# Kernel optimization log

Measured on AMD Instinct MI355X. Metric: run time of the kernel, lower is better.

## Reference

```python
"""Two layers of a causal hybrid decoder trunk with parallel gated token mixers.

Each layer (pre-RMSNorm, plain residual adds):
  h = RMSNorm(x)
  z = h @ W_in  -> [q | k | v | pooling channels | gate_a | gate_b]
  mixer A: causal dilated sliding-window attention, 3 head groups with
           (window, dilation) = (128,1), (512,4), (2048,16); keys gathered by
           stride; partial rotary (first quarter of head dims, theta 5e5);
           the groups' outputs are merged head-by-head with weights given by
           their softmax denominators.
  mixer B: causal multi-scale mean pooling (windows 2,4,8,16 on 4 channel
           groups, cumulative-sum form) minus the token, per-group linear map,
           per-channel scale.
  merge:   sigmoid(gate_a) * (A @ W_ya) + sigmoid(gate_b) * (B @ W_yb), then W_o.
  channel mixer: gated MLP with causal depthwise conv (width 3) on the
           up-projection before the SiLU gate.
  per-layer input: x += (p[i] @ W_ple) * sigmoid(RMSNorm(x) @ W_ple_gate).
Final RMSNorm.

Inputs: x (BATCH, SEQ, D_MODEL), p (DEPTH, BATCH, SEQ, 256), per-layer weights
stacked on a leading DEPTH axis. Output: (BATCH, SEQ, D_MODEL).
"""
import math
import jax, jax.numpy as jnp
from jax import lax

D_MODEL = 1024
BATCH = 32
SEQ = 2048
DEPTH = 2

HEAD_DIM = 128
HEADS_PER_GROUP = 4
ATTN_PATTERNS = ((128, 1), (512, 4), (2048, 16))
N_ATTN_GROUPS = len(ATTN_PATTERNS)
ATTN_WIDTH = N_ATTN_GROUPS * HEADS_PER_GROUP * HEAD_DIM
ATTN_OUT_WIDTH = HEADS_PER_GROUP * HEAD_DIM
ROPE_DIM = HEAD_DIM // 4
ROPE_THETA = 500000.0
BLOCK = 128
NEG_INF = -1e30
POOL_WINDOWS = (2, 4, 8, 16)
POOL_GROUP_WIDTH = D_MODEL // 4
POOL_WIDTH = len(POOL_WINDOWS) * POOL_GROUP_WIDTH
IN_WIDTH = 3 * ATTN_WIDTH + POOL_WIDTH + 2 * D_MODEL
D_FF = 2816
CONV_WIDTH = 3
PLE_DIM = 256
RMS_EPS = 1e-6


def rmsnorm(x, g):
    x32 = x.astype(jnp.float32)
    y = x32 * lax.rsqrt(jnp.mean(x32 * x32, axis=-1, keepdims=True) + RMS_EPS)
    return (y * g.astype(jnp.float32)).astype(x.dtype)


def partial_rotary(t, cos, sin):
    half = ROPE_DIM // 2
    t1 = t[..., :half].astype(jnp.float32)
    t2 = t[..., half:ROPE_DIM].astype(jnp.float32)
    c = cos[:, None, None, :]
    s = sin[:, None, None, :]
    rot = jnp.concatenate([t1 * c - t2 * s, t2 * c + t1 * s], axis=-1).astype(t.dtype)
    return jnp.concatenate([rot, t[..., ROPE_DIM:]], axis=-1)


def dilated_window_attention(q, k, v, window, dilation):
    """Causal attention of each query to keys at distances 0, d, 2d, ..., window.
    q, k, v: (B, S, H, hd). Positions with equal residue mod d form a
    contiguous subsequence (keys gathered by stride); in it the pattern is a
    sliding window of window // d, evaluated on banded 128-query blocks that
    see their own and the previous key block.
    Returns output (B, S, H, hd) float32 and log softmax denominator (B, S, H).
    """
    B, S, H, hd = q.shape
    span = BLOCK * dilation
    s_pad = -(-S // span) * span
    L = s_pad // dilation
    nb = L // BLOCK
    w_sub = window // dilation

    def to_blocks(t):
        t = jnp.pad(t, ((0, 0), (0, s_pad - S), (0, 0), (0, 0)))
        t = t.reshape(B, L, dilation, H, hd).transpose(0, 2, 1, 3, 4)
        return t.reshape(B, dilation, nb, BLOCK, H, hd)

    def with_prev(t):
        prev = jnp.pad(t, ((0, 0), (0, 0), (1, 0), (0, 0), (0, 0), (0, 0)))[:, :, :-1]
        return jnp.concatenate([prev, t], axis=3)

    qb = to_blocks(q)
    kk = with_prev(to_blocks(k))
    vv = with_prev(to_blocks(v))
    scores = jnp.einsum('brnqhd,brnkhd->brnhqk', qb, kk,
                        preferred_element_type=jnp.float32) * (hd ** -0.5)
    qi = jnp.arange(BLOCK)[:, None]
    ki = jnp.arange(2 * BLOCK)[None, :]
    diff = BLOCK + qi - ki
    band = (diff >= 0) & (diff <= w_sub)
    blk = jnp.arange(nb)[:, None, None]
    mask = band[None] & ((blk > 0) | (ki[None] >= BLOCK))
    scores = jnp.where(mask[None, None, :, None], scores, NEG_INF)
    lse = jax.nn.logsumexp(scores, axis=-1)
    probs = jnp.exp(scores - lse[..., None])
    out = jnp.einsum('brnhqk,brnkhd->brnqhd', probs.astype(v.dtype), vv,
                     preferred_element_type=jnp.float32)
    out = out.reshape(B, dilation, L, H, hd).transpose(0, 2, 1, 3, 4)
    out = out.reshape(B, s_pad, H, hd)[:, :S]
    lse = lse.transpose(0, 1, 2, 4, 3).reshape(B, dilation, L, H).transpose(0, 2, 1, 3)
    lse = lse.reshape(B, s_pad, H)[:, :S]
    return out, lse


def multiscale_pool_mixer(u, pool_w, pool_scale):
    """u: (B, S, POOL_WIDTH). Trailing mean over w positions (count of
    available positions near the start) minus the token, per channel group;
    then per-group linear map and per-channel scale."""
    B, S, _ = u.shape
    u32 = u.astype(jnp.float32)
    csum = jnp.cumsum(u32, axis=1)
    t = jnp.arange(S)
    groups = []
    for g, w in enumerate(POOL_WINDOWS):
        sl = slice(g * POOL_GROUP_WIDTH, (g + 1) * POOL_GROUP_WIDTH)
        cg = csum[..., sl]
        shifted = jnp.pad(cg, ((0, 0), (w, 0), (0, 0)))[:, :S]
        count = jnp.minimum(t + 1, w).astype(jnp.float32)
        groups.append((cg - shifted) / count[None, :, None] - u32[..., sl])
    pooled = jnp.stack(groups, axis=2).astype(u.dtype)
    mixed = jnp.einsum('bsgc,gcd->bsgd', pooled, pool_w).reshape(B, S, POOL_WIDTH)
    return mixed * pool_scale


def conv_gated_mlp(h, w_up, conv_w, conv_b, w_down):
    S = h.shape[1]
    u = h @ w_up
    y = conv_b
    for tap in range(CONV_WIDTH):
        shift = CONV_WIDTH - 1 - tap
        y = y + conv_w[tap] * jnp.pad(u, ((0, 0), (shift, 0), (0, 0)))[:, :S]
    gate, val = jnp.split(y, 2, axis=-1)
    return (jax.nn.silu(gate) * val) @ w_down


def setup_inputs(seed: int = 0) -> dict:
    key = jax.random.key(seed)
    ks = jax.random.split(key, 20)
    f32 = jnp.float32

    def nrm(k, shape, fan_in):
        return jax.random.normal(k, shape, f32) * (fan_in ** -0.5)

    def gain(k, shape):
        return 1.0 + 0.02 * jax.random.normal(k, shape, f32)

    return {
        'x': jax.random.normal(ks[0], (BATCH, SEQ, D_MODEL), f32),
        'p': jax.random.normal(ks[1], (DEPTH, BATCH, SEQ, PLE_DIM), f32),
        'g_mix': gain(ks[2], (DEPTH, D_MODEL)),
        'w_in': nrm(ks[3], (DEPTH, D_MODEL, IN_WIDTH), D_MODEL),
        'w_ya': nrm(ks[4], (DEPTH, ATTN_OUT_WIDTH, D_MODEL), ATTN_OUT_WIDTH),
        'w_yb': nrm(ks[5], (DEPTH, POOL_WIDTH, D_MODEL), POOL_WIDTH),
        'pool_w': nrm(ks[6], (DEPTH, len(POOL_WINDOWS), POOL_GROUP_WIDTH, POOL_GROUP_WIDTH), POOL_GROUP_WIDTH),
        'pool_scale': gain(ks[7], (DEPTH, POOL_WIDTH)),
        'w_o': nrm(ks[8], (DEPTH, D_MODEL, D_MODEL), D_MODEL),
        'g_ffn': gain(ks[9], (DEPTH, D_MODEL)),
        'w_up': nrm(ks[10], (DEPTH, D_MODEL, 2 * D_FF), D_MODEL),
        'conv_w': nrm(ks[11], (DEPTH, CONV_WIDTH, 2 * D_FF), CONV_WIDTH),
        'conv_b': 0.01 * jax.random.normal(ks[12], (DEPTH, 2 * D_FF), f32),
        'w_down': nrm(ks[13], (DEPTH, D_FF, D_MODEL), D_FF),
        'g_ple': gain(ks[14], (DEPTH, D_MODEL)),
        'w_ple': nrm(ks[15], (DEPTH, PLE_DIM, D_MODEL), PLE_DIM),
        'w_ple_gate': nrm(ks[16], (DEPTH, D_MODEL, D_MODEL), D_MODEL),
        'g_final': gain(ks[17], (D_MODEL,)),
    }


def reference(x, p, g_mix, w_in, w_ya, w_yb, pool_w, pool_scale, w_o, g_ffn,
              w_up, conv_w, conv_b, w_down, g_ple, w_ple, w_ple_gate, g_final):
    B, S, _ = x.shape
    pos = jnp.arange(S, dtype=jnp.float32)
    inv_freq = jnp.exp(jnp.arange(0, ROPE_DIM, 2, dtype=jnp.float32)
                       * (-math.log(ROPE_THETA) / ROPE_DIM))
    ang = pos[:, None] * inv_freq[None, :]
    cos, sin = jnp.cos(ang), jnp.sin(ang)
    split_at = [ATTN_WIDTH, 2 * ATTN_WIDTH, 3 * ATTN_WIDTH,
                3 * ATTN_WIDTH + POOL_WIDTH, 3 * ATTN_WIDTH + POOL_WIDTH + D_MODEL]
    head_shape = (B, S, N_ATTN_GROUPS, HEADS_PER_GROUP, HEAD_DIM)

    for i in range(DEPTH):
        h = rmsnorm(x, g_mix[i])
        z = h @ w_in[i]
        q, k, v, u_pool, gate_a, gate_b = jnp.split(z, split_at, axis=-1)
        q = partial_rotary(q.reshape(head_shape), cos, sin)
        k = partial_rotary(k.reshape(head_shape), cos, sin)
        v = v.reshape(head_shape)

        outs, lses = [], []
        for g, (window, dilation) in enumerate(ATTN_PATTERNS):
            o_g, lse_g = dilated_window_attention(q[:, :, g], k[:, :, g], v[:, :, g],
                                                  window, dilation)
            outs.append(o_g)
            lses.append(lse_g)
        weights = jax.nn.softmax(jnp.stack(lses, axis=0), axis=0)
        attn = jnp.sum(weights[..., None] * jnp.stack(outs, axis=0), axis=0)
        y_a = attn.reshape(B, S, ATTN_OUT_WIDTH).astype(x.dtype) @ w_ya[i]

        y_b = multiscale_pool_mixer(u_pool, pool_w[i], pool_scale[i]) @ w_yb[i]

        merged = jax.nn.sigmoid(gate_a) * y_a + jax.nn.sigmoid(gate_b) * y_b
        x = x + merged @ w_o[i]

        x = x + conv_gated_mlp(rmsnorm(x, g_ffn[i]), w_up[i], conv_w[i], conv_b[i], w_down[i])

        ple_gate = jax.nn.sigmoid(rmsnorm(x, g_ple[i]) @ w_ple_gate[i])
        x = x + (p[i] @ w_ple[i]) * ple_gate

    return rmsnorm(x, g_final)
```

## Files before the change

kernel.hip:

```cpp
#include <hip/hip_runtime.h>
#include <hip/hip_cooperative_groups.h>
#include <cstdio>
#include <cstdint>
#include <cmath>
namespace cg = cooperative_groups;

namespace pg8 {
#define PG8_LAS __attribute__((address_space(3)))
typedef unsigned short bf16_t;
typedef short bf16x8 __attribute__((ext_vector_type(8)));
typedef float f32x4 __attribute__((ext_vector_type(4)));
typedef unsigned u32x4 __attribute__((ext_vector_type(4)));
constexpr int BM = 256, BK = 64, HALF = 128, HTB = HALF * BK * 2  , STAGE_BYTES = 8 * HTB, NXCD = 8, WGM = 8;

__host__ __device__ __forceinline__ int lds_byte(int r, int c) { const int st = (r >> 4) * 2 + (c >> 5), rr = r & 15, cc = c & 31, ob = rr * 64 + cc * 2; return st * 1024 + (ob ^ (((ob >> 9) & 1) << 5)); }
__host__ __device__ __forceinline__ void stage_rc(int b, int& R, int& C) { const int st = b / 1024, sb = b % 1024, swz = sb ^ (((sb >> 9) & 1) << 5); R = (st >> 1) * 16 + swz / 64; C = (st & 1) * 32 + (swz % 64) / 2; }
__host__ __device__ __forceinline__ int perm32(int rho) { const int n = rho >> 4, i = rho & 15; return 8 * (i >> 2) + 4 * n + (i & 3); }

struct Unit { int pm, pn, ui; };
struct Gemm { const bf16_t* A; const bf16_t* Bt; int M, N, K; };

struct StaticOrder {
    int nM, nN, nwg, G, c, wgm;
    __host__ __device__ void init(int M, int N, int G_, int c_, int wgm_ = WGM) { nM = M / BM; nN = N / BM; nwg = nM * nN; G = G_; c = c_; wgm = wgm_; }
// ... 14 lines not shown
__device__ __forceinline__ void gemm_phase(PG8_LAS unsigned char* lds, const Gemm g, const Sched& S, const Epi& E, const int tid_in) {
    int tid_ = tid_in; asm volatile("" : "+v"(tid_));
    const int tid = tid_, wid = __builtin_amdgcn_readfirstlane(tid >> 6), lane = tid & 63, wr = wid >> 2, wc = wid & 3, fr = lane & 15, fq = lane >> 4;
    const int K = g.K, nt = K / BK;
    unsigned voffA[2], voffB[2];
#pragma unroll
    for (int i = 0; i < 2; ++i) { int R, C; stage_rc(tid * 16 + i * 8192, R, C); const int Rb = Epi::PERM ? ((R & ~31) + perm32(R & 31)) : R;
        voffA[i] = (unsigned)(R * K + C) * 2u; voffB[i] = (unsigned)(Rb * K + C) * 2u; }
    const size_t kstep = (size_t)(BK * 2);
    const size_t hstep = (size_t)HALF * K * 2;
    const size_t tstep = 2 * hstep;
    const unsigned ldsw = (unsigned)wid * 1024u;
    const int aoff = lds_byte(wr * 64 + fr, fq * 8), boff = lds_byte(wc * 32 + fr, fq * 8);
#define PG8_SA(b, h) (((b) * 2 + (h)) * HTB)
#define PG8_SB(b, h) ((4 + (b) * 2 + (h)) * HTB)
#define PG8_STAGE(bufoff, gbase, voff) do { const char* gb_ = (const char*)(gbase); asm volatile("" : "+s"(gb_));     \
        _Pragma("unroll") for (int _i = 0; _i < 2; ++_i) \
        __builtin_amdgcn_global_load_lds((const unsigned*)(gb_ + (voff)[_i]), (PG8_LAS unsigned*)(lds + (bufoff) + ldsw + _i * 8192), 16, 0, 0); } while (0)
#define PG8_LDA(dst, b, h) do { _Pragma("unroll") for (int m = 0; m < 4; ++m) _Pragma("unroll") for (int k = 0; k < 2; ++k) dst[m][k] = *(const PG8_LAS bf16x8*)(lds + PG8_SA(b, h) + aoff + m * 2048 + k * 1024); } while (0)
#define PG8_LDB(dst, b, h) do { _Pragma("unroll") for (int n = 0; n < 2; ++n) _Pragma("unroll") for (int k = 0; k < 2; ++k) dst[n][k] = *(const PG8_LAS bf16x8*)(lds + PG8_SB(b, h) + boff + n * 2048 + k * 1024); } while (0)
#define PG8_MMA(ai, bj, At, Bt) do { __builtin_amdgcn_s_setprio(1); _Pragma("unroll") for (int m = 0; m < 4; ++m) _Pragma("unroll") for (int n = 0; n < 2; ++n) _Pragma("unroll") for (int k = 0; k < 2; ++k) \
        acc[ai][bj][m][n] = __builtin_amdgcn_mfma_f32_16x16x32_bf16(Bt[n][k], At[m][k], acc[ai][bj][m][n], 0, 0, 0); __builtin_amdgcn_s_setprio(0); } while (0)
#define PG8_WAIT_V(n) asm volatile("s_waitcnt vmcnt(" #n ")" ::: "memory")
#define PG8_WAIT_VN(n) asm volatile("s_waitcnt vmcnt(%0)" :: "n"(n) : "memory")
#define PG8_WAIT_L(n) asm volatile("s_waitcnt lgkmcnt(" #n ")" ::: "memory")
#define PG8_BAR __builtin_amdgcn_s_barrier()
#define PG8_SCHED __builtin_amdgcn_sched_barrier(0)
    Unit cur, nxt; int ui = 0;
    if (!S.next(0, cur)) return;
    f32x4 acc[2][2][4][2];
#pragma unroll
    for (int a = 0; a < 2; ++a)
#pragma unroll
        for (int b = 0; b < 2; ++b)
#pragma unroll
            for (int m = 0; m < 4; ++m)
#pragma unroll
                for (int n = 0; n < 2; ++n) acc[a][b][m][n] = (f32x4){0.f, 0.f, 0.f, 0.f};
    bf16x8 At[4][2], B0[2][2], B1[2][2];
    const char* cA = (const char*)g.A + (size_t)cur.pm * tstep; const char* cB = (const char*)g.Bt + (size_t)cur.pn * tstep;
    S.a_ready(cur);
    if constexpr (SP2) {
        PG8_STAGE(PG8_SB(0, 0), cB, voffB); PG8_STAGE(PG8_SB(0, 1), cB + hstep, voffB); PG8_STAGE(PG8_SA(0, 0), cA, voffA); PG8_STAGE(PG8_SA(0, 1), cA + hstep, voffA);
        if (wr == 1) PG8_BAR;
        PG8_WAIT_V(2); PG8_BAR;
        PG8_STAGE(PG8_SB(1, 0), cB + kstep, voffB); PG8_STAGE(PG8_SA(1, 0), cA + kstep, voffA); PG8_STAGE(PG8_SB(1, 1), cB + hstep + kstep, voffB);
        PG8_WAIT_V(6); PG8_BAR;
    } else {
        PG8_STAGE(PG8_SB(0, 0), cB, voffB); PG8_STAGE(PG8_SA(0, 0), cA, voffA); PG8_STAGE(PG8_SB(0, 1), cB + hstep, voffB); PG8_STAGE(PG8_SA(0, 1), cA + hstep, voffA);
        if (wr == 1) PG8_BAR;
        PG8_WAIT_V(4); PG8_BAR;
        PG8_STAGE(PG8_SB(1, 0), cB + kstep, voffB); PG8_STAGE(PG8_SA(1, 0), cA + kstep, voffA); PG8_STAGE(PG8_SB(1, 1), cB + hstep + kstep, voffB);
        PG8_WAIT_V(6); PG8_BAR;
    }
    for (;;) {
        const bool has_next = S.next(ui + 1, nxt);
        const char* nA = has_next ? (const char*)g.A + (size_t)nxt.pm * tstep : cA; const char* nB = has_next ? (const char*)g.Bt + (size_t)nxt.pn * tstep : cB;
        for (int t = 0; t < nt; t += 2) {
            if constexpr (Epi::HOOKT >= 0) { if (t == Epi::HOOKT) E.hook(acc, cur, wr, wc, fr, fq); }
            const bool last = (t == nt - 2);
            const char* a1 = cA + (size_t)(t + 1) * kstep;
            const char* a2 = last ? nA : cA + (size_t)(t + 2) * kstep; const char* b2 = last ? nB : cB + (size_t)(t + 2) * kstep;
            const char* a3 = a2 + kstep; const char* b3 = b2 + kstep;
            if (last && has_next) S.a_ready(nxt);
            if constexpr (SP2) {
            const bool relax = (Epi::NST > 0) && (t == 0) && (ui > 0);
            PG8_LDB(B0, 0, 0); PG8_LDB(B1, 0, 1); PG8_SCHED; PG8_LDA(At, 0, 0); PG8_STAGE(PG8_SA(1, 1), a1 + hstep, voffA);
            if (relax) { PG8_WAIT_VN(8 + Epi::NST); } else { PG8_WAIT_V(8); } PG8_WAIT_L(0); PG8_BAR; PG8_MMA(0, 0, At, B0); PG8_MMA(0, 1, At, B1); PG8_BAR; PG8_SCHED;
            PG8_LDA(At, 0, 1); PG8_STAGE(PG8_SB(0, 0), b2, voffB); PG8_STAGE(PG8_SB(0, 1), b2 + hstep, voffB); PG8_STAGE(PG8_SA(0, 0), a2, voffA);
            if (relax) { PG8_WAIT_VN(8 + Epi::NST); } else { PG8_WAIT_V(8); } PG8_WAIT_L(0); PG8_BAR; PG8_MMA(1, 0, At, B0); PG8_MMA(1, 1, At, B1); PG8_BAR; PG8_SCHED;
            PG8_LDB(B0, 1, 0); PG8_LDB(B1, 1, 1); PG8_SCHED; PG8_LDA(At, 1, 0); PG8_STAGE(PG8_SA(0, 1), a2 + hstep, voffA);
            PG8_WAIT_V(8); PG8_WAIT_L(0); PG8_BAR; PG8_MMA(0, 0, At, B0); PG8_MMA(0, 1, At, B1); PG8_BAR; PG8_SCHED;
            PG8_LDA(At, 1, 1); PG8_STAGE(PG8_SB(1, 0), b3, voffB); PG8_STAGE(PG8_SB(1, 1), b3 + hstep, voffB); PG8_STAGE(PG8_SA(1, 0), a3, voffA);
            PG8_WAIT_V(8); PG8_WAIT_L(0); PG8_BAR; PG8_MMA(1, 0, At, B0); PG8_MMA(1, 1, At, B1); PG8_BAR; PG8_SCHED;
            } else {
            PG8_LDB(B0, 0, 0); PG8_SCHED; PG8_LDA(At, 0, 0); PG8_STAGE(PG8_SA(1, 1), a1 + hstep, voffA);
            PG8_WAIT_L(8); PG8_BAR; PG8_WAIT_L(0); PG8_MMA(0, 0, At, B0); PG8_BAR; PG8_SCHED;
            PG8_LDB(B1, 0, 1); PG8_STAGE(PG8_SB(0, 0), b2, voffB);
            PG8_BAR; PG8_WAIT_L(0); PG8_MMA(0, 1, At, B1); PG8_BAR;
            PG8_LDA(At, 0, 1); PG8_STAGE(PG8_SA(0, 0), a2, voffA);
            PG8_BAR; PG8_WAIT_L(0); PG8_MMA(1, 0, At, B0); PG8_BAR; PG8_SCHED;
            PG8_STAGE(PG8_SB(0, 1), b2 + hstep, voffB);
            PG8_WAIT_V(6); PG8_BAR; PG8_MMA(1, 1, At, B1); PG8_BAR;
            PG8_LDB(B0, 1, 0); PG8_SCHED; PG8_LDA(At, 1, 0); PG8_STAGE(PG8_SA(0, 1), a2 + hstep, voffA);
            PG8_WAIT_L(8); PG8_BAR; PG8_WAIT_L(0); PG8_MMA(0, 0, At, B0); PG8_BAR; PG8_SCHED;
            PG8_LDB(B1, 1, 1); PG8_STAGE(PG8_SB(1, 0), b3, voffB);
            PG8_BAR; PG8_WAIT_L(0); PG8_MMA(0, 1, At, B1); PG8_BAR;
            PG8_LDA(At, 1, 1); PG8_STAGE(PG8_SA(1, 0), a3, voffA);
            PG8_BAR; PG8_WAIT_L(0); PG8_MMA(1, 0, At, B0); PG8_BAR; PG8_SCHED;
            PG8_STAGE(PG8_SB(1, 1), b3 + hstep, voffB);
            PG8_WAIT_V(6); PG8_BAR; PG8_MMA(1, 1, At, B1); PG8_BAR;
            }
        }
// ... 2 lines not shown
        if (!has_next) break;
#pragma unroll
        for (int a = 0; a < 2; ++a)
#pragma unroll
            for (int b = 0; b < 2; ++b)
#pragma unroll
                for (int m = 0; m < 4; ++m)
#pragma unroll
                    for (int n = 0; n < 2; ++n) acc[a][b][m][n] = (f32x4){0.f, 0.f, 0.f, 0.f};
        cur = nxt; cA = nA; cB = nB; ++ui;
        if constexpr (ALIGN_EPI) { if (wr == 1) PG8_BAR; }
    }
    PG8_WAIT_V(0);
    if constexpr (!ALIGN_EPI) { if (wr == 0) PG8_BAR; }
    PG8_BAR;
    if constexpr (Epi::AFTER_DRAIN) { E.fused(acc, cur, wr, wc, fr, fq, lds, wid, lane); S.done(cur); }
#undef PG8_SA
#undef PG8_SB
#undef PG8_STAGE
#undef PG8_LDA
#undef PG8_LDB
#undef PG8_MMA
#undef PG8_WAIT_V
#undef PG8_WAIT_VN
#undef PG8_WAIT_L
#undef PG8_BAR
#undef PG8_SCHED
}
}

using pg8::bf16_t; using pg8::bf16x8; using pg8::f32x4; using pg8::u32x4; using pg8::cvt_pk_bf16;
#define LAS __attribute__((address_space(3)))
typedef short v4i16_t __attribute__((ext_vector_type(4)));
typedef unsigned u32x2 __attribute__((ext_vector_type(2)));

constexpr int DM = 1024, SEQ = 2048, BATCH = 32, MTOT = BATCH * SEQ, INW = 7680, DFF = 2816, PLED = 256, DEPTH = 2;
#ifndef MK_NCH
#define MK_NCH 2
#endif
constexpr int NCH = MK_NCH, MC = MTOT / NCH, NBC = BATCH / NCH;
constexpr float RMS_EPS = 1e-6f;
constexpr float QSCALE = 0.08838834764831845f * 1.4426950408889634f;
constexpr int NTHREADS = 512;
constexpr int RS_UNITS = 20;
constexpr int LDS_RS = 131072 + 1024;
constexpr int LDS_CW = LDS_RS + RS_UNITS * 1024;
constexpr int LDS_BYTES = LDS_CW + 4096;
// ... 60 lines not shown

__device__ __forceinline__ void rowscale4(const float* part, int row0, float (&rs)[4]) {
    f32x4 p[4][4];
#pragma unroll
    for (int m = 0; m < 4; ++m) { const f32x4* q = (const f32x4*)(part + (size_t)(row0 + 16 * m) * 16);
#pragma unroll
        for (int j = 0; j < 4; ++j) p[m][j] = q[j]; }
#pragma unroll
    for (int m = 0; m < 4; ++m) {
        float s = 0.f;
#pragma unroll
        for (int j = 0; j < 4; ++j) s += (p[m][j][0] + p[m][j][1]) + (p[m][j][2] + p[m][j][3]);
        rs[m] = __builtin_amdgcn_rsqf(s * (1.f / 1024.f) + RMS_EPS);
    }
    asm volatile("" : "+v"(rs[0]), "+v"(rs[1]), "+v"(rs[2]), "+v"(rs[3]) :: "memory");
}
__device__ __forceinline__ void rs4(const LAS float* tab, const float* part, const pg8::Unit& u, int row0, float (&rs)[4]) {
    if (u.ui < RS_UNITS) {
#pragma unroll
        for (int m = 0; m < 4; ++m) rs[m] = tab[u.ui * 256 + ((row0 + 16 * m) & 255)];
    } else rowscale4(part, row0, rs);
}
struct EpiZ {
    static constexpr bool PERM = true, AFTER_DRAIN = false; static constexpr int HOOKT = -1, NST = 16;
    const float* part; const float* rope; bf16_t* qkv; bf16_t* ugg; const LAS float* rstab;
    template <bool ROT> __device__ __forceinline__ void qkv_half(const f32x4 (&acc)[2][2][4][2], const pg8::Unit& u, int ai, int wr, int wc, int fr, int fq, bf16_t* base, int g, int pp, float qs) const {
        const int sh = 2 * g, row0 = u.pm * 256 + ai * 128 + wr * 64 + fr;
        float rs[4]; rs4(rstab, part, u, row0, rs);
        f32x4 cs[4][2];
        if (ROT) {
#pragma unroll
            for (int m = 0; m < 4; ++m) { const int t = (row0 + 16 * m) & 2047; cs[m][0] = *(const f32x4*)(rope + t * 16 + 4 * fq); cs[m][1] = *(const f32x4*)(rope + 32768 + t * 16 + 4 * fq); }
        }
#pragma unroll
        for (int m = 0; m < 4; ++m) {
            const int row = row0 + 16 * m;
            const float rq = rs[m] * qs;
            const int t = row & 2047, b = row >> 11;
            const int pos = ((t & ((1 << sh) - 1)) << (11 - sh)) + (t >> sh);
#pragma unroll
            for (int bj = 0; bj < 2; ++bj) {
                const int hh = (pp & 1) * 2 + bj;
                f32x4 v0 = acc[ai][bj][m][0] * rq, v1 = acc[ai][bj][m][1] * rq;
                if (ROT) { const f32x4 a0 = v0, a1 = v1; v0 = a0 * cs[m][0] - a1 * cs[m][1]; v1 = a1 * cs[m][0] + a0 * cs[m][1]; }
                bf16_t* dst = base + ((size_t)(((b * 3 + g) * 4 + hh) * 2048 + pos)) * 128 + wc * 32 + 8 * fq;
                *(u32x4*)dst = pack8(v0, v1);
            }
        }
        asm volatile("" ::: "memory");
    }
    __device__ __forceinline__ void operator()(const f32x4 (&acc)[2][2][4][2], const pg8::Unit& u, int wr, int wc, int, int) const {
        int ln_; asm volatile("v_mbcnt_lo_u32_b32 %0, -1, 0\n\tv_mbcnt_hi_u32_b32 %0, -1, %0" : "=v"(ln_)); const int fr = ln_ & 15, fq = ln_ >> 4;
        const int pn = u.pn;
        if (pn < 18) {
            const int kind = pn / 6, pp = pn - kind * 6, g = pp >> 1;
            bf16_t* base = qkv + (size_t)kind * MC * 1536;
            const float qs = (kind == 0) ? QSCALE : 1.f;
            if ((kind < 2) && (wc == 0)) { qkv_half<true>(acc, u, 0, wr, wc, fr, fq, base, g, pp, qs); qkv_half<true>(acc, u, 1, wr, wc, fr, fq, base, g, pp, qs); }
            else { qkv_half<false>(acc, u, 0, wr, wc, fr, fq, base, g, pp, qs); qkv_half<false>(acc, u, 1, wr, wc, fr, fq, base, g, pp, qs); }
        } else {
            const int reg = (pn - 18) >> 2, cb = ((pn - 18) & 3) * 256;
            bf16_t* base = ugg + (size_t)reg * MC * 1024;
#pragma unroll
            for (int ai = 0; ai < 2; ++ai) {
                const int row0 = u.pm * 256 + ai * 128 + wr * 64 + fr;
                float rs[4]; rs4(rstab, part, u, row0, rs);
#pragma unroll
                for (int m = 0; m < 4; ++m)
#pragma unroll
                    for (int bj = 0; bj < 2; ++bj) {
                        bf16_t* dst = base + (size_t)(row0 + 16 * m) * 1024 + cb + bj * 128 + wc * 32 + 8 * fq;
                        *(u32x4*)dst = pack8(acc[ai][bj][m][0] * rs[m], acc[ai][bj][m][1] * rs[m]);
                    }
                asm volatile("" ::: "memory");
            }
        }
    }
};
struct EpiAB {
    static constexpr bool PERM = true, AFTER_DRAIN = false; static constexpr int HOOKT = 8, NST = 16;
    const bf16_t* ga; const bf16_t* gb; bf16_t* merged;
    __device__ __forceinline__ void hook(f32x4 (&acc)[2][2][4][2], const pg8::Unit& u, int wr, int wc, int fr_in, int fq) const {
        int fr = fr_in; asm volatile("" : "+v"(fr));
#pragma unroll
        for (int ai = 0; ai < 2; ++ai) {
                const size_t off0 = (size_t)(u.pm * 256 + ai * 128 + wr * 64 + fr) * 1024 + u.pn * 256 + wc * 32 + 8 * fq;
                u32x4 ain[4][2], bin[4][2];
#pragma unroll
                for (int mm = 0; mm < 4; ++mm)
#pragma unroll
                    for (int bj = 0; bj < 2; ++bj) { ain[mm][bj] = *(const u32x4*)(ga + off0 + (size_t)mm * 16384 + bj * 128); bin[mm][bj] = *(const u32x4*)(gb + off0 + (size_t)mm * 16384 + bj * 128); }
#pragma unroll
                for (int mm = 0; mm < 4; ++mm)
#pragma unroll
                    for (int bj = 0; bj < 2; ++bj) {
                        f32x4 a0, a1, b0, b1; unpack8(ain[mm][bj], a0, a1); unpack8(bin[mm][bj], b0, b1);
#pragma unroll
                        for (int e = 0; e < 4; ++e) {
                            const float ea = __builtin_amdgcn_exp2f(-1.4426950408889634f * a0[e]), eb = __builtin_amdgcn_exp2f(-1.4426950408889634f * fmaxf(b0[e], -30.f));
                            acc[ai][bj][mm][0][e] *= (1.f + eb) * __builtin_amdgcn_rcpf(1.f + ea);
                            const float fa = __builtin_amdgcn_exp2f(-1.4426950408889634f * a1[e]), fb = __builtin_amdgcn_exp2f(-1.4426950408889634f * fmaxf(b1[e], -30.f));
                            acc[ai][bj][mm][1][e] *= (1.f + fb) * __builtin_amdgcn_rcpf(1.f + fa);
                        }
                    }
                asm volatile("" ::: "memory");
        }
    }
    __device__ __forceinline__ void operator()(const f32x4 (&acc)[2][2][4][2], const pg8::Unit& u, int wr, int wc, int, int) const {
        int ln_; asm volatile("v_mbcnt_lo_u32_b32 %0, -1, 0\n\tv_mbcnt_hi_u32_b32 %0, -1, %0" : "=v"(ln_)); const int fr = ln_ & 15, fq = ln_ >> 4;
#pragma unroll
        for (int ai = 0; ai < 2; ++ai) {
            const size_t off0 = (size_t)(u.pm * 256 + ai * 128 + wr * 64 + fr) * 1024 + u.pn * 256 + wc * 32 + 8 * fq;
            u32x4 bin[4][2];
#pragma unroll
            for (int m = 0; m < 4; ++m)
#pragma unroll
                for (int bj = 0; bj < 2; ++bj) bin[m][bj] = *(const u32x4*)(gb + off0 + (size_t)m * 16384 + bj * 128);
#pragma unroll
            for (int m = 0; m < 4; ++m)
#pragma unroll
                for (int bj = 0; bj < 2; ++bj) {
                    f32x4 b0, b1; unpack8(bin[m][bj], b0, b1);
                    f32x4 v0 = acc[ai][bj][m][0], v1 = acc[ai][bj][m][1];
#pragma unroll
                    for (int e = 0; e < 4; ++e) { v0[e] *= sigm(fmaxf(b0[e], -30.f)); v1[e] *= sigm(fmaxf(b1[e], -30.f)); }
                    *(u32x4*)(merged + off0 + (size_t)m * 16384 + bj * 128) = pack8(v0, v1);
                }
            asm volatile("" ::: "memory");
        }
    }
};
template <int MODE> struct EpiRes {
    static constexpr bool PERM = true, AFTER_DRAIN = false; static constexpr int HOOKT = -1, NST = 24;
    const bf16_t* base; bf16_t* xb; float* part; const bf16_t* pw; const float* partin; const LAS float* rstab;
    __device__ __forceinline__ void operator()(const f32x4 (&acc)[2][2][4][2], const pg8::Unit& u, int wr, int wc, int, int) const {
        int ln_; asm volatile("v_mbcnt_lo_u32_b32 %0, -1, 0\n\tv_mbcnt_hi_u32_b32 %0, -1, %0" : "=v"(ln_)); const int fr = ln_ & 15, fq = ln_ >> 4;
#pragma unroll
        for (int ai = 0; ai < 2; ++ai) {
            const int row0 = u.pm * 256 + ai * 128 + wr * 64 + fr;
            const size_t off0 = (size_t)row0 * 1024 + u.pn * 256 + wc * 32 + 8 * fq;
            float rs[4] = {1.f, 1.f, 1.f, 1.f};
            if (MODE == 1) rs4(rstab, partin, u, row0, rs);
            u32x4 bin[4][2], pin[4][2];
#pragma unroll
            for (int m = 0; m < 4; ++m)
#pragma unroll
                for (int bj = 0; bj < 2; ++bj) {
                    bin[m][bj] = *(const u32x4*)(base + off0 + (size_t)m * 16384 + bj * 128);
                    if (MODE == 1) pin[m][bj] = *(const u32x4*)(pw + off0 + (size_t)m * 16384 + bj * 128);
                }
#pragma unroll
            for (int m = 0; m < 4; ++m) {
                float sq = 0.f;
#pragma unroll
                for (int bj = 0; bj < 2; ++bj) {
                    const size_t off = off0 + (size_t)m * 16384 + bj * 128;
                    f32x4 v0, v1; unpack8(bin[m][bj], v0, v1);
                    f32x4 a0 = acc[ai][bj][m][0], a1 = acc[ai][bj][m][1];
                    if (MODE == 1) {
                        f32x4 p0, p1; unpack8(pin[m][bj], p0, p1);
#pragma unroll
                        for (int e = 0; e < 4; ++e) { a0[e] = p0[e] * sigm(rs[m] * a0[e]); a1[e] = p1[e] * sigm(rs[m] * a1[e]); }
                    }
                    v0 += a0; v1 += a1;
                    *(u32x4*)(xb + off) = pack8(v0, v1);
                    sq += ((v0[0] * v0[0] + v0[1] * v0[1]) + (v0[2] * v0[2] + v0[3] * v0[3])) + ((v1[0] * v1[0] + v1[1] * v1[1]) + (v1[2] * v1[2] + v1[3] * v1[3]));
                }
                sq = xsum16(sq); sq = xsum32(sq);
                if (fq == 0) part[(size_t)(row0 + 16 * m) * 16 + u.pn * 4 + wc] = sq;
            }
            asm volatile("" ::: "memory");
        }
    }
};
struct EpiNull {
    static constexpr bool PERM = true, AFTER_DRAIN = false; static constexpr int HOOKT = -1;
    float* sink;
    __device__ __forceinline__ void operator()(const f32x4 (&acc)[2][2][4][2], const pg8::Unit& u, int wr, int wc, int, int) const {
        int ln_; asm volatile("v_mbcnt_lo_u32_b32 %0, -1, 0\n\tv_mbcnt_hi_u32_b32 %0, -1, %0" : "=v"(ln_)); const int fr = ln_ & 15, fq = ln_ >> 4;
        float s = 0.f;
#pragma unroll
        for (int ai = 0; ai < 2; ++ai)
#pragma unroll
            for (int bj = 0; bj < 2; ++bj)
#pragma unroll
                for (int m = 0; m < 4; ++m) s += acc[ai][bj][m][0][0] + acc[ai][bj][m][1][3];
        if (s == 12345.678f) sink[0] = s;
    }
};
struct EpiF32 {
    static constexpr bool PERM = true, AFTER_DRAIN = false; static constexpr int HOOKT = -1, NST = 16;
    bf16_t* o;
    __device__ __forceinline__ void operator()(const f32x4 (&acc)[2][2][4][2], const pg8::Unit& u, int wr, int wc, int, int) const {
        int ln_; asm volatile("v_mbcnt_lo_u32_b32 %0, -1, 0\n\tv_mbcnt_hi_u32_b32 %0, -1, %0" : "=v"(ln_)); const int fr = ln_ & 15, fq = ln_ >> 4;
#pragma unroll
        for (int ai = 0; ai < 2; ++ai)
#pragma unroll
            for (int m = 0; m < 4; ++m) {
                const int row = u.pm * 256 + ai * 128 + wr * 64 + m * 16 + fr;
#pragma unroll
                for (int bj = 0; bj < 2; ++bj) {
                    const size_t off = (size_t)row * 1024 + u.pn * 256 + bj * 128 + wc * 32 + 8 * fq;
                    *(u32x4*)(o + off) = pack8(acc[ai][bj][m][0], acc[ai][bj][m][1]);
                }
            }
    }
};
template <int N> __device__ __forceinline__ float shift_rows(float cur, float prev) {
    const int t = __builtin_amdgcn_update_dpp(0, __float_as_int(prev), 0x120 + N, 0xf, 0xf, false);
    const int r = __builtin_amdgcn_update_dpp(t, __float_as_int(cur), 0x110 + N, 0xf, 0xf, false);
    return __int_as_float(r);
}
__device__ __forceinline__ float silu_mul(float g, float v) { return g * sigm(g) * v; }
struct EpiConv {
    static constexpr bool PERM = true, AFTER_DRAIN = false; static constexpr int HOOKT = -1, NST = 48;
    const float* part; const float* cw; const float* cb; bf16_t* act; float* hb; const LAS float* rstab; LAS float* cwtab;
    __device__ __forceinline__ void operator()(const f32x4 (&acc)[2][2][4][2], const pg8::Unit& u, int wr, int wc, int, int) const {
        int ln_; asm volatile("v_mbcnt_lo_u32_b32 %0, -1, 0\n\tv_mbcnt_hi_u32_b32 %0, -1, %0" : "=v"(ln_)); const int fr = ln_ & 15, fq = ln_ >> 4;
        const int cbase = u.pn * 128 + wc * 32 + 8 * fq, lc = wc * 32 + 8 * fq;
        {
            const int t = wr * 256 + wc * 64 + fq * 16 + fr;
            if (t < 256) { const int k = t >> 5, c4 = (t & 31) * 4, kk = k & 3;
                const float* src = (kk < 3 ? cw + (size_t)kk * 2 * DFF : cb) + (k >> 2) * DFF + u.pn * 128 + c4;
                const f32x4 v = *(const f32x4*)src;
                *(LAS f32x4*)(cwtab + k * 128 + c4) = v; }
            asm volatile("s_waitcnt vmcnt(0) lgkmcnt(0)" ::: "memory"); __builtin_amdgcn_s_barrier(); asm volatile("" ::: "memory");
        }
#pragma unroll
        for (int ai = 0; ai < 2; ++ai) {
            float rs[4]; rs4(rstab, part, u, u.pm * 256 + ai * 128 + wr * 64 + fr, rs);
            const int blk = u.pm * 4 + ai * 2 + wr;
#pragma unroll
            for (int n = 0; n < 2; ++n) {
                const int c0 = cbase + 4 * n;
                const LAS float* ct = cwtab + lc + 4 * n;
                const f32x4 w0g = *(const LAS f32x4*)(ct), w1g = *(const LAS f32x4*)(ct + 128), w2g = *(const LAS f32x4*)(ct + 256), bg = *(const LAS f32x4*)(ct + 384),
                            w0v = *(const LAS f32x4*)(ct + 512), w1v = *(const LAS f32x4*)(ct + 640), w2v = *(const LAS f32x4*)(ct + 768), bv = *(const LAS f32x4*)(ct + 896);
                f32x4 pg = {0.f, 0.f, 0.f, 0.f}, pv = pg;
#pragma unroll
                for (int m = 0; m < 4; ++m) {
                    const int row = u.pm * 256 + ai * 128 + wr * 64 + m * 16 + fr;
// ... 36 lines not shown
#pragma unroll
    for (int o = 1; o < 64; o <<= 1) v += __shfl_xor(v, o);
    return v;
}
__device__ __forceinline__ void prologue(const Args& a, LAS unsigned char* lds, const int tid_in) {
    int tid_ = tid_in; asm volatile("" : "+v"(tid_));
    const int tid = tid_, lane = tid & 63, wid = tid >> 6;
    const int gw = blockIdx.x * 8 + wid, NGW = gridDim.x * 8;
    const int gt = blockIdx.x * NTHREADS + tid, NT = gridDim.x * NTHREADS;
    unsigned char* ws = a.ws;
    {
        LAS float* scr = (LAS float*)(lds + wid * 16384);
        constexpr int I_IN = 16 * 240, I_YA = 8 * 32, I_O = 16 * 32, I_UP = 16 * 176, I_DN = 44 * 32, I_PLE = 4 * 32, I_PG = 16 * 32;
        constexpr int I_L = I_IN + I_YA + I_O + I_UP + I_DN + I_PLE + I_PG;
        for (int it = gw; it < 2 * I_L; it += NGW) {
            const int l = it / I_L; int r = it - l * I_L;
            unsigned char* wl = ws + O_W + (size_t)l * SZ_WL;
            if (r < I_IN) { const int kb = r / 240, nb = r % 240; tr_item(a.in[3] + (size_t)l * DM * INW, INW, DM, a.in[2] + l * DM, (bf16_t*)(wl + WO_IN), kb * 64, nb * 32, nb * 32, scr, lane, (nb < 96) && ((nb & 3) == 0)); continue; } r -= I_IN;
            if (r < I_YA) { const int kb = r / 32, nb = r % 32; tr_item(a.in[4] + (size_t)l * 512 * DM, DM, 1536, nullptr, (bf16_t*)(wl + WO_YA), kb * 64, nb * 32, nb * 32, scr, lane); continue; } r -= I_YA;
            if (r < I_O) { const int kb = r / 32, nb = r % 32; tr_item(a.in[8] + (size_t)l * DM * DM, DM, DM, nullptr, (bf16_t*)(wl + WO_O), kb * 64, nb * 32, nb * 32, scr, lane); continue; } r -= I_O;
            if (r < I_UP) { const int kb = r / 176, nb = r % 176; const int nd0 = nb * 32, pn = nd0 >> 8, bj = (nd0 >> 7) & 1, cc = nd0 & 127;
                tr_item(a.in[10] + (size_t)l * DM * 2 * DFF, 2 * DFF, DM, a.in[9] + l * DM, (bf16_t*)(wl + WO_UP), kb * 64, bj * DFF + pn * 128 + cc, nd0, scr, lane); continue; } r -= I_UP;
            if (r < I_DN) { const int kb = r / 32, nb = r % 32; tr_item(a.in[13] + (size_t)l * DFF * DM, DM, DFF, nullptr, (bf16_t*)(wl + WO_DN), kb * 64, nb * 32, nb * 32, scr, lane); continue; } r -= I_DN;
            if (r < I_PLE) { const int kb = r / 32, nb = r % 32; tr_item(a.in[15] + (size_t)l * PLED * DM, DM, PLED, nullptr, (bf16_t*)(wl + WO_PLE), kb * 64, nb * 32, nb * 32, scr, lane); continue; } r -= I_PLE;
            { const int kb = r / 32, nb = r % 32; tr_item(a.in[16] + (size_t)l * DM * DM, DM, DM, a.in[14] + l * DM, (bf16_t*)(wl + WO_PG), kb * 64, nb * 32, nb * 32, scr, lane); }
        }
    }
    {
        LAS float* pws = (LAS float*)(lds + wid * 16384);
        for (int it = gw; it < 2 * 64 * 16; it += NGW) {
            const int nb = it & 15, kb = (it >> 4) & 63, l = it >> 10, g = kb >> 4, k0 = (kb & 15) * 16, n = nb * 64 + lane;
            const float* pwp = a.in[6] + ((size_t)(l * 4 + g) * 256 + k0) * 256;
            LDS_WAIT();
#pragma unroll
            for (int i = 0; i < 16; ++i) *(LAS f32x4*)(pws + (i * 64 + lane) * 4) = *(const f32x4*)(pwp + (i * 64 + lane) * 4);
            LDS_WAIT();
            const float* wy = a.in[5] + (size_t)l * DM * DM + (size_t)(g * 256) * DM + n;
            const float* ps = a.in[7] + l * DM + g * 256;
            float s[16];
#pragma unroll
            for (int kk = 0; kk < 16; ++kk) s[kk] = 0.f;
#pragma unroll 4
            for (int j = 0; j < 256; j += 4) {
                float y[4];
#pragma unroll
                for (int jj = 0; jj < 4; ++jj) y[jj] = wy[(size_t)(j + jj) * DM] * ps[j + jj];
#pragma unroll
                for (int kk = 0; kk < 16; ++kk) { const f32x4 p = *(const LAS f32x4*)(pws + kk * 256 + j); s[kk] += (p[0] * y[0] + p[1] * y[1]) + (p[2] * y[2] + p[3] * y[3]); }
// ... 376 lines not shown
        fill_rs((LAS float*)(lds + LDS_RS), ssa, MC, INW, GX, BX, tidv);
#if MK_STAGGER
        if ((BX >> 3) & 1) { for (int i = 0; i < MK_STAGGER; ++i) __builtin_amdgcn_s_sleep(127); }
#endif
        EpiZ E{ssa, (const float*)(ws + O_ROPE), (bf16_t*)(ws + O_Q), (bf16_t*)(ws + O_UP), (const LAS float*)(lds + LDS_RS)};
        GEMM_CALL(EpiZ, g, E);
#if MK_DUPNULL & 1
        { EpiNull EN{(float*)(ws + O_BAR + 65536)}; GEMM_CALL(EpiNull, g, EN); }
#endif
    } else if (sub == 1 && (MK_MASK & 2)) {
        attn_phase(lds, (const bf16_t*)(ws + O_Q), (const bf16_t*)(ws + O_Q) + (size_t)MC * 1536, (const bf16_t*)(ws + O_Q) + (size_t)2 * MC * 1536, (bf16_t*)(ws + O_OG), (float*)(ws + O_LSE), tidv);
#if MK_DUPATT
        attn_phase(lds, (const bf16_t*)(ws + O_Q), (const bf16_t*)(ws + O_Q) + (size_t)MC * 1536, (const bf16_t*)(ws + O_Q) + (size_t)2 * MC * 1536, (bf16_t*)(ws + O_OG), (float*)(ws + O_LSE), tidv);
#endif
        pool_phase((const bf16_t*)(ws + O_UP), (bf16_t*)(ws + O_ATTN), tidv);
    } else if (sub == 2 && (MK_MASK & 4)) {
        merge_phase((const bf16_t*)(ws + O_OG), (const float*)(ws + O_LSE), (bf16_t*)(ws + O_ATTN), tidv);
    } else if (sub == 3 && (MK_MASK & 8)) {
        pg8::Gemm g{(const bf16_t*)(ws + O_ATTN), (const bf16_t*)(wl + WO_YA), MC, DM, 1536};
        EpiAB E{(const bf16_t*)(ws + O_UP) + (size_t)MC * 1024, (const bf16_t*)(ws + O_UP) + (size_t)2 * MC * 1024, (bf16_t*)(ws + O_MERGED)};
        GEMM_CALL(EpiAB, g, E);
    } else if (sub == 4 && (MK_MASK & 16)) {
        pg8::Gemm g{(const bf16_t*)(ws + O_MERGED), (const bf16_t*)(wl + WO_O), MC, DM, DM};
        EpiRes<0> E{xb0, xb1, ssb, nullptr, nullptr, nullptr};
        GEMM_CALL(EpiRes<0>, g, E);
    } else if (sub == 5 && (MK_MASK & 32)) {
        pg8::Gemm g{xb1, (const bf16_t*)(wl + WO_UP), MC, 2 * DFF, DM};
        fill_rs((LAS float*)(lds + LDS_RS), ssb, MC, 2 * DFF, GX, BX, tidv);
        EpiConv E{ssb, a.in[11] + (size_t)l * 3 * 2 * DFF, a.in[12] + (size_t)l * 2 * DFF, (bf16_t*)(ws + O_ACT), (float*)(ws + O_HB), (const LAS float*)(lds + LDS_RS), (LAS float*)(lds + LDS_CW)};
        GEMM_CALL(EpiConv, g, E);
#if MK_DUPNULL & 2
        { EpiNull EN{(float*)(ws + O_BAR + 65536)}; GEMM_CALL(EpiNull, g, EN); }
#endif
    } else if (sub == 6 && (MK_MASK & 64)) {
        fixup_phase((const float*)(ws + O_HB), a.in[11] + (size_t)l * 3 * 2 * DFF, a.in[12] + (size_t)l * 2 * DFF, (bf16_t*)(ws + O_ACT), tidv);
        { pg8::Gemm g{(const bf16_t*)(ws + O_PB) + ((size_t)l * MTOT + r0) * PLED, (const bf16_t*)(wl + WO_PLE), MC, DM, PLED};
          EpiF32 E{(bf16_t*)(ws + O_PW)};
          GEMM_CALL(EpiF32, g, E); }
    } else if (sub == 7 && (MK_MASK & 128)) {
        { pg8::Gemm g{(const bf16_t*)(ws + O_ACT), (const bf16_t*)(wl + WO_DN), MC, DM, DFF};
          EpiRes<0> E{xb1, xb2, ssc, nullptr, nullptr, nullptr};
          GEMM_CALL(EpiRes<0>, g, E); }
    } else if (MK_MASK & 256) {
        pg8::Gemm g{xb2, (const bf16_t*)(wl + WO_PG), MC, DM, DM};
        fill_rs((LAS float*)(lds + LDS_RS), ssc, MC, DM, GX, BX, tidv);
        EpiRes<1> E{xb2, xb0, ssa, (const bf16_t*)(ws + O_PW), ssc, (const LAS float*)(lds + LDS_RS)};
        GEMM_CALL(EpiRes<1>, g, E);
    }
}

#undef tidv
template <bool COOP>
__global__ void __launch_bounds__(NTHREADS, 2) fwd(Args a) {
    extern __shared__ __attribute__((aligned(16))) unsigned char lds_raw[];
    LAS unsigned char* lds = (LAS unsigned char*)lds_raw;
    const int wid0 = __builtin_amdgcn_readfirstlane((int)threadIdx.x >> 6);
    XcdBarrier bar; bar.bar = nullptr; bar.x = 0; bar.st = nullptr;
    if constexpr (COOP) {
        volatile LAS unsigned* st = (volatile LAS unsigned*)(lds + 131072);
        if (threadIdx.x < 2) st[threadIdx.x] = 0u;
        __syncthreads();
        bar = xcd_barrier_post((unsigned*)(a.ws + O_BAR), st);
    }
    int s = a.lo;
    if (s == 0 && s < a.hi) { if (MK_MASK & 512) prologue(a, lds, make_tid(wid0));
#if MK_DUP & 512
        prologue(a, lds, make_tid(wid0));
#endif
 ++s; if constexpr (COOP) { if (s < a.hi) cg::this_grid().sync(); } }
// ... 45 lines not shown
```

Before: 6.899 ms.

## Fuse PLE projection GEMM into PLE-gate GEMM via concatenated K dimension

Removes the separate p@W_ple GEMM by packing the W_ple and W_ple_gate weights into one 1280-wide K operand. The activations p and x are laid side by side in a 1280-stride buffer, so one GEMM runs over K=1280. An epilogue hook at k-step 4 writes the partial PLE product to a buffer and zeroes the accumulators, so the gate part is accumulated separately. It also drops the relaxed vmcnt wait path and the lane-id recomputation in the epilogues. The trade is that a full GEMM launch and its A/B loads are replaced by a copy pass and a mid-loop hook store, which adds a dependency on the hook timing.

New measurement: 6.879 ms. About the same (-0.3%).

```diff
diff --git a/kernel.hip b/kernel.hip
--- a/kernel.hip
+++ b/kernel.hip
@@ -60,7 +60,6 @@
 #define PG8_MMA(ai, bj, At, Bt) do { __builtin_amdgcn_s_setprio(1); _Pragma("unroll") for (int m = 0; m < 4; ++m) _Pragma("unroll") for (int n = 0; n < 2; ++n) _Pragma("unroll") for (int k = 0; k < 2; ++k) \
         acc[ai][bj][m][n] = __builtin_amdgcn_mfma_f32_16x16x32_bf16(Bt[n][k], At[m][k], acc[ai][bj][m][n], 0, 0, 0); __builtin_amdgcn_s_setprio(0); } while (0)
 #define PG8_WAIT_V(n) asm volatile("s_waitcnt vmcnt(" #n ")" ::: "memory")
-#define PG8_WAIT_VN(n) asm volatile("s_waitcnt vmcnt(%0)" :: "n"(n) : "memory")
 #define PG8_WAIT_L(n) asm volatile("s_waitcnt lgkmcnt(" #n ")" ::: "memory")
 #define PG8_BAR __builtin_amdgcn_s_barrier()
 #define PG8_SCHED __builtin_amdgcn_sched_barrier(0)
@@ -102,11 +101,10 @@
             const char* a3 = a2 + kstep; const char* b3 = b2 + kstep;
             if (last && has_next) S.a_ready(nxt);
             if constexpr (SP2) {
-            const bool relax = (Epi::NST > 0) && (t == 0) && (ui > 0);
             PG8_LDB(B0, 0, 0); PG8_LDB(B1, 0, 1); PG8_SCHED; PG8_LDA(At, 0, 0); PG8_STAGE(PG8_SA(1, 1), a1 + hstep, voffA);
-            if (relax) { PG8_WAIT_VN(8 + Epi::NST); } else { PG8_WAIT_V(8); } PG8_WAIT_L(0); PG8_BAR; PG8_MMA(0, 0, At, B0); PG8_MMA(0, 1, At, B1); PG8_BAR; PG8_SCHED;
+            PG8_WAIT_V(8); PG8_WAIT_L(0); PG8_BAR; PG8_MMA(0, 0, At, B0); PG8_MMA(0, 1, At, B1); PG8_BAR; PG8_SCHED;
             PG8_LDA(At, 0, 1); PG8_STAGE(PG8_SB(0, 0), b2, voffB); PG8_STAGE(PG8_SB(0, 1), b2 + hstep, voffB); PG8_STAGE(PG8_SA(0, 0), a2, voffA);
-            if (relax) { PG8_WAIT_VN(8 + Epi::NST); } else { PG8_WAIT_V(8); } PG8_WAIT_L(0); PG8_BAR; PG8_MMA(1, 0, At, B0); PG8_MMA(1, 1, At, B1); PG8_BAR; PG8_SCHED;
+            PG8_WAIT_V(8); PG8_WAIT_L(0); PG8_BAR; PG8_MMA(1, 0, At, B0); PG8_MMA(1, 1, At, B1); PG8_BAR; PG8_SCHED;
             PG8_LDB(B0, 1, 0); PG8_LDB(B1, 1, 1); PG8_SCHED; PG8_LDA(At, 1, 0); PG8_STAGE(PG8_SA(0, 1), a2 + hstep, voffA);
             PG8_WAIT_V(8); PG8_WAIT_L(0); PG8_BAR; PG8_MMA(0, 0, At, B0); PG8_MMA(0, 1, At, B1); PG8_BAR; PG8_SCHED;
             PG8_LDA(At, 1, 1); PG8_STAGE(PG8_SB(1, 0), b3, voffB); PG8_STAGE(PG8_SB(1, 1), b3 + hstep, voffB); PG8_STAGE(PG8_SA(1, 0), a3, voffA);
@@ -155,7 +153,6 @@
 #undef PG8_LDB
 #undef PG8_MMA
 #undef PG8_WAIT_V
-#undef PG8_WAIT_VN
 #undef PG8_WAIT_L
 #undef PG8_BAR
 #undef PG8_SCHED
@@ -262,7 +259,7 @@
     } else rowscale4(part, row0, rs);
 }
 struct EpiZ {
-    static constexpr bool PERM = true, AFTER_DRAIN = false; static constexpr int HOOKT = -1, NST = 16;
+    static constexpr bool PERM = true, AFTER_DRAIN = false; static constexpr int HOOKT = -1;
     const float* part; const float* rope; bf16_t* qkv; bf16_t* ugg; const LAS float* rstab;
     template <bool ROT> __device__ __forceinline__ void qkv_half(const f32x4 (&acc)[2][2][4][2], const pg8::Unit& u, int ai, int wr, int wc, int fr, int fq, bf16_t* base, int g, int pp, float qs) const {
         const int sh = 2 * g, row0 = u.pm * 256 + ai * 128 + wr * 64 + fr;
@@ -289,8 +286,7 @@
         }
         asm volatile("" ::: "memory");
     }
-    __device__ __forceinline__ void operator()(const f32x4 (&acc)[2][2][4][2], const pg8::Unit& u, int wr, int wc, int, int) const {
-        int ln_; asm volatile("v_mbcnt_lo_u32_b32 %0, -1, 0\n\tv_mbcnt_hi_u32_b32 %0, -1, %0" : "=v"(ln_)); const int fr = ln_ & 15, fq = ln_ >> 4;
+    __device__ __forceinline__ void operator()(const f32x4 (&acc)[2][2][4][2], const pg8::Unit& u, int wr, int wc, int fr, int fq) const {
         const int pn = u.pn;
         if (pn < 18) {
             const int kind = pn / 6, pp = pn - kind * 6, g = pp >> 1;
@@ -318,7 +314,7 @@
     }
 };
 struct EpiAB {
-    static constexpr bool PERM = true, AFTER_DRAIN = false; static constexpr int HOOKT = 8, NST = 16;
+    static constexpr bool PERM = true, AFTER_DRAIN = false; static constexpr int HOOKT = 8;
     const bf16_t* ga; const bf16_t* gb; bf16_t* merged;
     __device__ __forceinline__ void hook(f32x4 (&acc)[2][2][4][2], const pg8::Unit& u, int wr, int wc, int fr_in, int fq) const {
         int fr = fr_in; asm volatile("" : "+v"(fr));
@@ -346,8 +342,7 @@
                 asm volatile("" ::: "memory");
         }
     }
-    __device__ __forceinline__ void operator()(const f32x4 (&acc)[2][2][4][2], const pg8::Unit& u, int wr, int wc, int, int) const {
-        int ln_; asm volatile("v_mbcnt_lo_u32_b32 %0, -1, 0\n\tv_mbcnt_hi_u32_b32 %0, -1, %0" : "=v"(ln_)); const int fr = ln_ & 15, fq = ln_ >> 4;
+    __device__ __forceinline__ void operator()(const f32x4 (&acc)[2][2][4][2], const pg8::Unit& u, int wr, int wc, int fr, int fq) const {
 #pragma unroll
         for (int ai = 0; ai < 2; ++ai) {
             const size_t off0 = (size_t)(u.pm * 256 + ai * 128 + wr * 64 + fr) * 1024 + u.pn * 256 + wc * 32 + 8 * fq;
@@ -371,14 +366,28 @@
     }
 };
 template <int MODE> struct EpiRes {
-    static constexpr bool PERM = true, AFTER_DRAIN = false; static constexpr int HOOKT = -1, NST = 24;
-    const bf16_t* base; bf16_t* xb; float* part; const bf16_t* pw; const float* partin; const LAS float* rstab;
-    __device__ __forceinline__ void operator()(const f32x4 (&acc)[2][2][4][2], const pg8::Unit& u, int wr, int wc, int, int) const {
-        int ln_; asm volatile("v_mbcnt_lo_u32_b32 %0, -1, 0\n\tv_mbcnt_hi_u32_b32 %0, -1, %0" : "=v"(ln_)); const int fr = ln_ & 15, fq = ln_ >> 4;
+    static constexpr bool PERM = true, AFTER_DRAIN = false; static constexpr int HOOKT = (MODE == 1) ? 4 : -1;
+    const bf16_t* base; bf16_t* xb; float* part; bf16_t* pw; const float* partin; const LAS float* rstab; int ldb, ldo;
+    __device__ __forceinline__ void hook(f32x4 (&acc)[2][2][4][2], const pg8::Unit& u, int wr, int wc, int fr_in, int fq) const {
+        int fr = fr_in; asm volatile("" : "+v"(fr));
+#pragma unroll
+        for (int ai = 0; ai < 2; ++ai)
+#pragma unroll
+            for (int m = 0; m < 4; ++m)
+#pragma unroll
+                for (int bj = 0; bj < 2; ++bj) {
+                    const size_t off = (size_t)(u.pm * 256 + ai * 128 + wr * 64 + m * 16 + fr) * 1024 + u.pn * 256 + bj * 128 + wc * 32 + 8 * fq;
+                    *(u32x4*)(pw + off) = pack8(acc[ai][bj][m][0], acc[ai][bj][m][1]);
+                    acc[ai][bj][m][0] = (f32x4){0.f, 0.f, 0.f, 0.f}; acc[ai][bj][m][1] = (f32x4){0.f, 0.f, 0.f, 0.f};
+                }
+        asm volatile("" ::: "memory");
+    }
+    __device__ __forceinline__ void operator()(const f32x4 (&acc)[2][2][4][2], const pg8::Unit& u, int wr, int wc, int fr, int fq) const {
 #pragma unroll
         for (int ai = 0; ai < 2; ++ai) {
             const int row0 = u.pm * 256 + ai * 128 + wr * 64 + fr;
-            const size_t off0 = (size_t)row0 * 1024 + u.pn * 256 + wc * 32 + 8 * fq;
+            const int colp = u.pn * 256 + wc * 32 + 8 * fq;
+            const size_t offb = (size_t)row0 * ldb + colp, offo = (size_t)row0 * ldo + colp, offp = (size_t)row0 * 1024 + colp;
             float rs[4] = {1.f, 1.f, 1.f, 1.f};
             if (MODE == 1) rs4(rstab, partin, u, row0, rs);
             u32x4 bin[4][2], pin[4][2];
@@ -386,15 +395,14 @@
             for (int m = 0; m < 4; ++m)
 #pragma unroll
                 for (int bj = 0; bj < 2; ++bj) {
-                    bin[m][bj] = *(const u32x4*)(base + off0 + (size_t)m * 16384 + bj * 128);
-                    if (MODE == 1) pin[m][bj] = *(const u32x4*)(pw + off0 + (size_t)m * 16384 + bj * 128);
+                    bin[m][bj] = *(const u32x4*)(base + offb + (size_t)m * 16 * ldb + bj * 128);
+                    if (MODE == 1) pin[m][bj] = *(const u32x4*)(pw + offp + (size_t)m * 16384 + bj * 128);
                 }
 #pragma unroll
             for (int m = 0; m < 4; ++m) {
                 float sq = 0.f;
 #pragma unroll
                 for (int bj = 0; bj < 2; ++bj) {
-                    const size_t off = off0 + (size_t)m * 16384 + bj * 128;
                     f32x4 v0, v1; unpack8(bin[m][bj], v0, v1);
                     f32x4 a0 = acc[ai][bj][m][0], a1 = acc[ai][bj][m][1];
                     if (MODE == 1) {
@@ -403,7 +411,7 @@
                         for (int e = 0; e < 4; ++e) { a0[e] = p0[e] * sigm(rs[m] * a0[e]); a1[e] = p1[e] * sigm(rs[m] * a1[e]); }
                     }
                     v0 += a0; v1 += a1;
-                    *(u32x4*)(xb + off) = pack8(v0, v1);
+                    *(u32x4*)(xb + offo + (size_t)m * 16 * ldo + bj * 128) = pack8(v0, v1);
                     sq += ((v0[0] * v0[0] + v0[1] * v0[1]) + (v0[2] * v0[2] + v0[3] * v0[3])) + ((v1[0] * v1[0] + v1[1] * v1[1]) + (v1[2] * v1[2] + v1[3] * v1[3]));
                 }
                 sq = xsum16(sq); sq = xsum32(sq);
@@ -413,26 +421,10 @@
         }
     }
 };
-struct EpiNull {
+struct EpiF32 {
     static constexpr bool PERM = true, AFTER_DRAIN = false; static constexpr int HOOKT = -1;
-    float* sink;
-    __device__ __forceinline__ void operator()(const f32x4 (&acc)[2][2][4][2], const pg8::Unit& u, int wr, int wc, int, int) const {
-        int ln_; asm volatile("v_mbcnt_lo_u32_b32 %0, -1, 0\n\tv_mbcnt_hi_u32_b32 %0, -1, %0" : "=v"(ln_)); const int fr = ln_ & 15, fq = ln_ >> 4;
-        float s = 0.f;
-#pragma unroll
-        for (int ai = 0; ai < 2; ++ai)
-#pragma unroll
-            for (int bj = 0; bj < 2; ++bj)
-#pragma unroll
-                for (int m = 0; m < 4; ++m) s += acc[ai][bj][m][0][0] + acc[ai][bj][m][1][3];
-        if (s == 12345.678f) sink[0] = s;
-    }
-};
-struct EpiF32 {
-    static constexpr bool PERM = true, AFTER_DRAIN = false; static constexpr int HOOKT = -1, NST = 16;
     bf16_t* o;
-    __device__ __forceinline__ void operator()(const f32x4 (&acc)[2][2][4][2], const pg8::Unit& u, int wr, int wc, int, int) const {
-        int ln_; asm volatile("v_mbcnt_lo_u32_b32 %0, -1, 0\n\tv_mbcnt_hi_u32_b32 %0, -1, %0" : "=v"(ln_)); const int fr = ln_ & 15, fq = ln_ >> 4;
+    __device__ __forceinline__ void operator()(const f32x4 (&acc)[2][2][4][2], const pg8::Unit& u, int wr, int wc, int fr, int fq) const {
 #pragma unroll
         for (int ai = 0; ai < 2; ++ai)
 #pragma unroll
@@ -453,10 +445,9 @@
 }
 __device__ __forceinline__ float silu_mul(float g, float v) { return g * sigm(g) * v; }
 struct EpiConv {
-    static constexpr bool PERM = true, AFTER_DRAIN = false; static constexpr int HOOKT = -1, NST = 48;
+    static constexpr bool PERM = true, AFTER_DRAIN = false; static constexpr int HOOKT = -1;
     const float* part; const float* cw; const float* cb; bf16_t* act; float* hb; const LAS float* rstab; LAS float* cwtab;
-    __device__ __forceinline__ void operator()(const f32x4 (&acc)[2][2][4][2], const pg8::Unit& u, int wr, int wc, int, int) const {
-        int ln_; asm volatile("v_mbcnt_lo_u32_b32 %0, -1, 0\n\tv_mbcnt_hi_u32_b32 %0, -1, %0" : "=v"(ln_)); const int fr = ln_ & 15, fq = ln_ >> 4;
+    __device__ __forceinline__ void operator()(const f32x4 (&acc)[2][2][4][2], const pg8::Unit& u, int wr, int wc, int fr, int fq) const {
         const int cbase = u.pn * 128 + wc * 32 + 8 * fq, lc = wc * 32 + 8 * fq;
         {
             const int t = wr * 256 + wc * 64 + fq * 16 + fr;
@@ -539,8 +530,8 @@
             if (r < I_UP) { const int kb = r / 176, nb = r % 176; const int nd0 = nb * 32, pn = nd0 >> 8, bj = (nd0 >> 7) & 1, cc = nd0 & 127;
                 tr_item(a.in[10] + (size_t)l * DM * 2 * DFF, 2 * DFF, DM, a.in[9] + l * DM, (bf16_t*)(wl + WO_UP), kb * 64, bj * DFF + pn * 128 + cc, nd0, scr, lane); continue; } r -= I_UP;
             if (r < I_DN) { const int kb = r / 32, nb = r % 32; tr_item(a.in[13] + (size_t)l * DFF * DM, DM, DFF, nullptr, (bf16_t*)(wl + WO_DN), kb * 64, nb * 32, nb * 32, scr, lane); continue; } r -= I_DN;
-            if (r < I_PLE) { const int kb = r / 32, nb = r % 32; tr_item(a.in[15] + (size_t)l * PLED * DM, DM, PLED, nullptr, (bf16_t*)(wl + WO_PLE), kb * 64, nb * 32, nb * 32, scr, lane); continue; } r -= I_PLE;
-            { const int kb = r / 32, nb = r % 32; tr_item(a.in[16] + (size_t)l * DM * DM, DM, DM, a.in[14] + l * DM, (bf16_t*)(wl + WO_PG), kb * 64, nb * 32, nb * 32, scr, lane); }
+            if (r < I_PLE) { const int kb = r / 32, nb = r % 32; tr_item(a.in[15] + (size_t)l * PLED * DM, DM, 1280, nullptr, (bf16_t*)(wl + WO_PLE), kb * 64, nb * 32, nb * 32, scr, lane); continue; } r -= I_PLE;
+            { const int kb = r / 32, nb = r % 32; tr_item(a.in[16] + (size_t)l * DM * DM, DM, 1280, a.in[14] + l * DM, (bf16_t*)(wl + WO_PLE) + 256, kb * 64, nb * 32, nb * 32, scr, lane); }
         }
     }
     {
@@ -963,7 +954,7 @@
         GEMM_CALL(EpiAB, g, E);
     } else if (sub == 4 && (MK_MASK & 16)) {
         pg8::Gemm g{(const bf16_t*)(ws + O_MERGED), (const bf16_t*)(wl + WO_O), MC, DM, DM};
-        EpiRes<0> E{xb0, xb1, ssb, nullptr, nullptr, nullptr};
+        EpiRes<0> E{xb0, xb1, ssb, nullptr, nullptr, nullptr, 1024, 1024};
         GEMM_CALL(EpiRes<0>, g, E);
     } else if (sub == 5 && (MK_MASK & 32)) {
         pg8::Gemm g{xb1, (const bf16_t*)(wl + WO_UP), MC, 2 * DFF, DM};
@@ -975,17 +966,18 @@
 #endif
     } else if (sub == 6 && (MK_MASK & 64)) {
         fixup_phase((const float*)(ws + O_HB), a.in[11] + (size_t)l * 3 * 2 * DFF, a.in[12] + (size_t)l * 2 * DFF, (bf16_t*)(ws + O_ACT), tidv);
-        { pg8::Gemm g{(const bf16_t*)(ws + O_PB) + ((size_t)l * MTOT + r0) * PLED, (const bf16_t*)(wl + WO_PLE), MC, DM, PLED};
-          EpiF32 E{(bf16_t*)(ws + O_PW)};
-          GEMM_CALL(EpiF32, g, E); }
+        {
+          int tid_ = tidv; asm volatile("" : "+v"(tid_));
+          const u32x4* src = (const u32x4*)((const bf16_t*)(ws + O_PB) + ((size_t)l * MTOT + r0) * PLED);
+          for (int id = blockIdx.x * NTHREADS + tid_; id < MC * 32; id += gridDim.x * NTHREADS) *(u32x4*)(xb2 + (size_t)(id >> 5) * 1280 + (id & 31) * 8) = src[id]; }
     } else if (sub == 7 && (MK_MASK & 128)) {
         { pg8::Gemm g{(const bf16_t*)(ws + O_ACT), (const bf16_t*)(wl + WO_DN), MC, DM, DFF};
-          EpiRes<0> E{xb1, xb2, ssc, nullptr, nullptr, nullptr};
+          EpiRes<0> E{xb1, xb2 + 256, ssc, nullptr, nullptr, nullptr, 1024, 1280};
           GEMM_CALL(EpiRes<0>, g, E); }
     } else if (MK_MASK & 256) {
-        pg8::Gemm g{xb2, (const bf16_t*)(wl + WO_PG), MC, DM, DM};
+        pg8::Gemm g{xb2, (const bf16_t*)(wl + WO_PLE), MC, DM, 1280};
         fill_rs((LAS float*)(lds + LDS_RS), ssc, MC, DM, GX, BX, tidv);
-        EpiRes<1> E{xb2, xb0, ssa, (const bf16_t*)(ws + O_PW), ssc, (const LAS float*)(lds + LDS_RS)};
+        EpiRes<1> E{xb2 + 256, xb0, ssa, (bf16_t*)(ws + O_PW), ssc, (const LAS float*)(lds + LDS_RS), 1280, 1024};
         GEMM_CALL(EpiRes<1>, g, E);
     }
 }
```
